# Performance work log

Measured on AMD Instinct MI355X. Metric: run time of the kernel, lower is better.

Reference implementation:

```python
"""Hybrid parallel-branch backbone block for a diffusion / flow-matching generator over latent tokens.

Inputs:
  x      (BATCH, SEQ, D_MODEL)      noisy latent tokens, flattened GRID_W-wide latent grid
  c      (BATCH, D_MODEL)           per-sample conditioning vector (timestep + pooled condition)
  ctx    (BATCH, CTX_LEN, D_MODEL)  context tokens (un-noised prefix of the same trunk)
  c_ctx  (D_MODEL,)                 learned constant modulation vector for context tokens
  plus per-layer weights stacked over DEPTH.
Output:
  (BATCH, SEQ, D_MODEL) latent stream after DEPTH layers and a final RMSNorm.

Each layer is one adaLN-modulated pre-norm mixer sub-layer. A single combined input projection
feeds two parallel token mixers (A: grouped-query attention with per-head q/k RMSNorm and 2-D axial
rotary positions; B: FNet 2-D Fourier mixing per channel group), each with a Mamba-style SiLU gate
path; each branch is projected to D_MODEL, the branches are merged with per-channel sigmoid gates
computed from the input, and one output projection feeds a gated residual add.
"""
import jax, jax.numpy as jnp
from jax import lax

D_MODEL = 2048
BATCH = 4
SEQ = 2048
DEPTH = 2

CTX_LEN = 256
GRID_W = 64
HEAD_DIM = 128
ATT_W = (3 * D_MODEL) // 4
N_Q_HEADS = ATT_W // HEAD_DIM
N_KV_HEADS = 4
Q_PER_KV = N_Q_HEADS // N_KV_HEADS
KV_W = N_KV_HEADS * HEAD_DIM
FNET_W = D_MODEL // 4
N_FNET_GROUPS = 4
FNET_GROUP = FNET_W // N_FNET_GROUPS
ROPE_THETA = 10000.0
ROPE_AXIS_DIM = HEAD_DIM // 2
ROPE_NFREQ = ROPE_AXIS_DIM // 2
Q_BLOCK = 128
EPS = 1e-6

OFF_Q = 0
OFF_K = OFF_Q + ATT_W
OFF_V = OFF_K + KV_W
OFF_ZA = OFF_V + KV_W
OFF_UB = OFF_ZA + ATT_W
OFF_ZB = OFF_UB + FNET_W
OFF_GA = OFF_ZB + FNET_W
OFF_GB = OFF_GA + D_MODEL
IN_W = OFF_GB + D_MODEL
R_ZA = 0
R_UB = OFF_UB - OFF_ZA
R_ZB = OFF_ZB - OFF_ZA
R_GA = OFF_GA - OFF_ZA
R_GB = OFF_GB - OFF_ZA


def _rmsnorm(x, g):
    xf = x.astype(jnp.float32)
    y = xf * lax.rsqrt(jnp.mean(xf * xf, axis=-1, keepdims=True) + EPS)
    return (y * g.astype(jnp.float32)).astype(x.dtype)


def _modulate(h, shift, scale):
    return h * (1 + scale) + shift


def _heads(p, lo, n_heads):
    b, n, _ = p.shape
    return p[..., lo:lo + n_heads * HEAD_DIM].reshape(b, n, n_heads, HEAD_DIM)


def _axial_rope_tables(n_tokens):
    rows = n_tokens // GRID_W
    row_pos = jnp.repeat(jnp.arange(rows, dtype=jnp.float32), GRID_W)
    col_pos = jnp.tile(jnp.arange(GRID_W, dtype=jnp.float32), rows)
    inv = ROPE_THETA ** (-jnp.arange(ROPE_NFREQ, dtype=jnp.float32) / ROPE_NFREQ)
    ang = jnp.stack([row_pos[:, None] * inv, col_pos[:, None] * inv], axis=1)
    return jnp.cos(ang), jnp.sin(ang)


def _rope(x, cos, sin):
    b, n, h, _ = x.shape
    xf = x.astype(jnp.float32).reshape(b, n, h, 2, 2, ROPE_NFREQ)
    x1, x2 = xf[..., 0, :], xf[..., 1, :]
    cc, ss = cos[None, :, None], sin[None, :, None]
    out = jnp.stack([x1 * cc - x2 * ss, x2 * cc + x1 * ss], axis=-2)
    return out.reshape(b, n, h, HEAD_DIM).astype(x.dtype)


def _attention(q, k, v):
    b, n = q.shape[:2]
    nblk = n // Q_BLOCK
    qb = q.reshape(b, nblk, Q_BLOCK, N_KV_HEADS, Q_PER_KV, HEAD_DIM).transpose(1, 0, 2, 3, 4, 5)

    def block(qi):
        s = jnp.einsum('bqhgd,bkhd->bhgqk', qi, k, preferred_element_type=jnp.float32)
        w = jax.nn.softmax(s, axis=-1).astype(v.dtype)
        return jnp.einsum('bhgqk,bkhd->bqhgd', w, v)

    o = lax.map(block, qb)
    return o.transpose(1, 0, 2, 3, 4, 5).reshape(b, n, ATT_W)


def _fourier_mix(u):
    b, n, _ = u.shape
    ug = u.astype(jnp.float32).reshape(b, n, N_FNET_GROUPS, FNET_GROUP)
    y = jnp.fft.fftn(ug, axes=(1, 3), norm="ortho").real
    return y.reshape(b, n, FNET_W).astype(u.dtype)


def _merge(p_rest, attn, w_pa, w_pb, w_o):
    z_a = p_rest[..., R_ZA:R_UB]
    u_b = p_rest[..., R_UB:R_ZB]
    z_b = p_rest[..., R_ZB:R_GA]
    g_a = jax.nn.sigmoid(p_rest[..., R_GA:R_GB])
    g_b = jax.nn.sigmoid(p_rest[..., R_GB:])
    y_a = (attn * jax.nn.silu(z_a)) @ w_pa
    y_b = (_fourier_mix(u_b) * jax.nn.silu(z_b)) @ w_pb
    return (g_a * y_a + g_b * y_b) @ w_o


def setup_inputs(seed: int = 0) -> dict:
    key = jax.random.key(seed)
    ks = jax.random.split(key, 16)
    f32 = jnp.float32
    nrm = lambda k, shape, s: jax.random.normal(k, shape, f32) * s
    return {
        "x": nrm(ks[0], (BATCH, SEQ, D_MODEL), 1.0),
        "c": nrm(ks[1], (BATCH, D_MODEL), 1.0),
        "ctx": nrm(ks[2], (BATCH, CTX_LEN, D_MODEL), 1.0),
        "c_ctx": nrm(ks[3], (D_MODEL,), 1.0),
        "w_ada": nrm(ks[4], (DEPTH, D_MODEL, 3 * D_MODEL), D_MODEL ** -0.5),
        "b_ada": nrm(ks[5], (DEPTH, 3 * D_MODEL), 0.01),
        "norm_g": 1.0 + nrm(ks[6], (DEPTH, D_MODEL), 0.01),
        "w_in": nrm(ks[7], (DEPTH, D_MODEL, IN_W), D_MODEL ** -0.5),
        "q_norm_g": 1.0 + nrm(ks[8], (DEPTH, HEAD_DIM), 0.01),
        "k_norm_g": 1.0 + nrm(ks[9], (DEPTH, HEAD_DIM), 0.01),
        "w_proj_a": nrm(ks[10], (DEPTH, ATT_W, D_MODEL), ATT_W ** -0.5),
        "w_proj_b": nrm(ks[11], (DEPTH, FNET_W, D_MODEL), FNET_W ** -0.5),
        "w_out": nrm(ks[12], (DEPTH, D_MODEL, D_MODEL), D_MODEL ** -0.5),
        "final_g": 1.0 + nrm(ks[13], (D_MODEL,), 0.01),
    }


def reference(x, c, ctx, c_ctx, w_ada, b_ada, norm_g, w_in, q_norm_g, k_norm_g,
              w_proj_a, w_proj_b, w_out, final_g):
    n_lat = x.shape[1]
    cos, sin = _axial_rope_tables(n_lat)
    q_scale = HEAD_DIM ** -0.5
    silu_c = jax.nn.silu(c)
    silu_cc = jax.nn.silu(c_ctx)
    xs, cs = x, ctx
    for l in range(DEPTH):
        last = l == DEPTH - 1
        w_l = w_in[l]
        shift, scale, gate = jnp.split(silu_c @ w_ada[l] + b_ada[l], 3, axis=-1)
        shift_c, scale_c, gate_c = jnp.split(silu_cc @ w_ada[l] + b_ada[l], 3, axis=-1)
        h = _modulate(_rmsnorm(xs, norm_g[l]), shift[:, None], scale[:, None])
        hc = _modulate(_rmsnorm(cs, norm_g[l]), shift_c, scale_c)

        pc_kv = hc @ w_l[:, OFF_K:OFF_ZA]
        kc = _rmsnorm(_heads(pc_kv, 0, N_KV_HEADS), k_norm_g[l])
        vc = _heads(pc_kv, KV_W, N_KV_HEADS)

        p = h @ w_l
        q = _rope(_rmsnorm(_heads(p, OFF_Q, N_Q_HEADS), q_norm_g[l]), cos, sin) * q_scale
        k = _rope(_rmsnorm(_heads(p, OFF_K, N_KV_HEADS), k_norm_g[l]), cos, sin)
        v = _heads(p, OFF_V, N_KV_HEADS)
        attn = _attention(q, jnp.concatenate([k, kc], axis=1), jnp.concatenate([v, vc], axis=1))
        y = _merge(p[..., OFF_ZA:], attn, w_proj_a[l], w_proj_b[l], w_out[l])
        new_xs = xs + gate[:, None] * y

        if not last:
            qc = _rmsnorm(_heads(hc @ w_l[:, OFF_Q:OFF_K], 0, N_Q_HEADS), q_norm_g[l]) * q_scale
            attn_c = _attention(qc, kc, vc)
            yc = _merge(hc @ w_l[:, OFF_ZA:], attn_c, w_proj_a[l], w_proj_b[l], w_out[l])
            cs = cs + gate_c * yc
        xs = new_xs
    return _rmsnorm(xs, final_g)
```

## Files before the change

### kernel.hip

```cpp
#include <hip/hip_runtime.h>
#include <hip/hip_cooperative_groups.h>
#include <cstdio>
#include <cstdint>
namespace cg = cooperative_groups;

#ifndef MK_ONE_LAUNCH
#define MK_ONE_LAUNCH 1
#endif
#ifndef MK_XCD_BAR
#define MK_XCD_BAR 1
#endif
#ifndef PROBE_REP
#define PROBE_REP (-1)
#endif
#define NREP(k) ((k) == PROBE_REP ? 2 : 1)


#define LAS __attribute__((address_space(3)))
typedef unsigned short bf16_t;
typedef short bf16x8 __attribute__((ext_vector_type(8)));
typedef short s16x4 __attribute__((ext_vector_type(4)));
typedef float f32x4 __attribute__((ext_vector_type(4)));
typedef float f32x16 __attribute__((ext_vector_type(16)));
typedef unsigned u32x4 __attribute__((ext_vector_type(4)));
// ... 29 lines not shown
constexpr size_t WS_AB = 361 * MiB;
constexpr size_t WS_ACAT = 370 * MiB;
constexpr size_t WS_MM = 406 * MiB;
constexpr size_t WS_CS1 = 442 * MiB;
constexpr size_t WS_PART = 450 * MiB;
constexpr size_t WS_END = 514 * MiB;

constexpr int LDS_BYTES = 147456;
constexpr int LDS_X = 131072;
constexpr int LDS_MISC = 131072 + 8192;
constexpr int CW_CTXCNT = 3520;
constexpr size_t CTL_ZERO_BYTES = 16384;

__device__ __forceinline__ unsigned cvt_pk_bf16(float lo, float hi) { unsigned r; asm volatile("v_cvt_pk_bf16_f32 %0, %1, %2" : "=v"(r) : "v"(lo), "v"(hi)); return r; }
__device__ __forceinline__ float bf_lo(unsigned w) { return __uint_as_float(w << 16); }
__device__ __forceinline__ float bf_hi(unsigned w) { return __uint_as_float(w & 0xffff0000u); }
__device__ __forceinline__ float bf2f(bf16_t v) { return __uint_as_float((unsigned)v << 16); }
__device__ __forceinline__ unsigned f2bf(float f) { unsigned u = __builtin_bit_cast(unsigned, f); return (u + 0x7fffu + ((u >> 16) & 1u)) >> 16; }
__device__ __forceinline__ float sigmoidf_(float x) { return __builtin_amdgcn_rcpf(1.f + __builtin_amdgcn_exp2f(-1.4426950408889634f * x)); }
__device__ __forceinline__ int ufl(int v) { return __builtin_amdgcn_readfirstlane(v); }
__device__ __forceinline__ size_t ufl64(size_t v) { const unsigned lo = __builtin_amdgcn_readfirstlane((unsigned)v), hi = __builtin_amdgcn_readfirstlane((unsigned)(v >> 32)); return ((size_t)hi << 32) | lo; }
__device__ __forceinline__ float wave_sum(float v) {
#pragma unroll
    for (int o = 1; o < 64; o <<= 1) v += __shfl_xor(v, o);
    return v;
}

namespace pg8 {
constexpr int BM = 256, BK = 64, HALF = 128, HTB = HALF * BK * 2, STAGE_BYTES = 8 * HTB;
__host__ __device__ __forceinline__ int lds_byte(int r, int c) { const int st = (r >> 4) * 2 + (c >> 5), rr = r & 15, cc = c & 31, ob = rr * 64 + cc * 2; return st * 1024 + (ob ^ (((ob >> 9) & 1) << 5)); }
__host__ __device__ __forceinline__ void stage_rc(int b, int& R, int& C) { const int st = b / 1024, sb = b % 1024, swz = sb ^ (((sb >> 9) & 1) << 5); R = (st >> 1) * 16 + swz / 64; C = (st & 1) * 32 + (swz % 64) / 2; }
__host__ __device__ __forceinline__ int perm32(int rho) { const int n = rho >> 4, i = rho & 15; return 8 * (i >> 2) + 4 * n + (i & 3); }

struct Unit { int kind, pm, pn, nt; const char* a; const char* b; };

__device__ __forceinline__ void tile_decode(int L, int nM, int nN, int& pm, int& pn) {
    const int nwg = nM * nN; int wgid = L;
    { const int q = nwg / 8, r = nwg % 8, xcd = wgid % 8, off = wgid / 8; wgid = (xcd < r ? xcd * (q + 1) : r * (q + 1) + (xcd - r) * q) + off; }
    const int nig = 8 * nN, gid = wgid / nig, fm = gid * 8, gsz = (nM - fm) < 8 ? (nM - fm) : 8;
    pm = fm + ((wgid % nig) % gsz); pn = (wgid % nig) / gsz;
}

template <class Epi, class Sched>
__device__ __forceinline__ void gemm_phase(LAS unsigned char* lds, const int K, const Sched& S, const Epi& E) {
    int tid = threadIdx.x; asm volatile("" : "+v"(tid));
    const int wid = __builtin_amdgcn_readfirstlane(tid >> 6), lane = tid & 63, wr = wid >> 2, wc = wid & 3, fr = lane & 15, fq = lane >> 4;
    unsigned voffA[2], voffB[2];
#pragma unroll
    for (int i = 0; i < 2; ++i) { int R, C; stage_rc(tid * 16 + i * 8192, R, C); const int Rb = (R & ~31) + perm32(R & 31);
        voffA[i] = (unsigned)(R * K + C) * 2u; voffB[i] = (unsigned)(Rb * K + C) * 2u; }
    const size_t kstep = (size_t)(BK * 2);
    const size_t hstep = (size_t)HALF * K * 2;
    const unsigned ldsw = (unsigned)wid * 1024u;
    const int aoff = lds_byte(wr * 64 + fr, fq * 8), boff = lds_byte(wc * 32 + fr, fq * 8);
#define PG8_SA(b, h) (((b) * 2 + (h)) * HTB)
#define PG8_SB(b, h) ((4 + (b) * 2 + (h)) * HTB)
#define PG8_STAGE(bufoff, gbase, voff) do { _Pragma("unroll") for (int _i = 0; _i < 2; ++_i) \
        __builtin_amdgcn_global_load_lds((const unsigned*)((const char*)(gbase) + (voff)[_i]), (LAS unsigned*)(lds + (bufoff) + ldsw + _i * 8192), 16, 0, 0); } while (0)
#define PG8_LDA(dst, b, h) do { _Pragma("unroll") for (int m = 0; m < 4; ++m) _Pragma("unroll") for (int k = 0; k < 2; ++k) dst[m][k] = *(const LAS bf16x8*)(lds + PG8_SA(b, h) + aoff + m * 2048 + k * 1024); } while (0)
#define PG8_LDB(dst, b, h) do { _Pragma("unroll") for (int n = 0; n < 2; ++n) _Pragma("unroll") for (int k = 0; k < 2; ++k) dst[n][k] = *(const LAS bf16x8*)(lds + PG8_SB(b, h) + boff + n * 2048 + k * 1024); } while (0)
#define PG8_MMA(ai, bj, At, Bt) do { __builtin_amdgcn_s_setprio(1); _Pragma("unroll") for (int m = 0; m < 4; ++m) _Pragma("unroll") for (int n = 0; n < 2; ++n) _Pragma("unroll") for (int k = 0; k < 2; ++k) \
        acc[ai][bj][m][n] = __builtin_amdgcn_mfma_f32_16x16x32_bf16(Bt[n][k], At[m][k], acc[ai][bj][m][n], 0, 0, 0); __builtin_amdgcn_s_setprio(0); } while (0)
#define PG8_WAIT_V(n) asm volatile("s_waitcnt vmcnt(" #n ")" ::: "memory")
#define PG8_WAIT_L(n) asm volatile("s_waitcnt lgkmcnt(" #n ")" ::: "memory")
#define PG8_BAR __builtin_amdgcn_s_barrier()
#define PG8_SCHED __builtin_amdgcn_sched_barrier(0)
    Unit cur, nxt; int ui = 0;
    if (!S.next(0, cur)) return;
    f32x4 acc[2][2][4][2];
#pragma unroll
    for (int a = 0; a < 2; ++a)
#pragma unroll
        for (int b = 0; b < 2; ++b)
#pragma unroll
            for (int m = 0; m < 4; ++m)
#pragma unroll
                for (int n = 0; n < 2; ++n) acc[a][b][m][n] = (f32x4){0.f, 0.f, 0.f, 0.f};
    bf16x8 At[4][2], B0[2][2], B1[2][2];
    const char* cA = cur.a; const char* cB = cur.b;
    PG8_STAGE(PG8_SB(0, 0), cB, voffB); PG8_STAGE(PG8_SB(0, 1), cB + hstep, voffB); PG8_STAGE(PG8_SA(0, 0), cA, voffA); PG8_STAGE(PG8_SA(0, 1), cA + hstep, voffA);
    if (wr == 1) PG8_BAR;
    PG8_WAIT_V(2); PG8_BAR;
    PG8_STAGE(PG8_SB(1, 0), cB + kstep, voffB); PG8_STAGE(PG8_SA(1, 0), cA + kstep, voffA); PG8_STAGE(PG8_SB(1, 1), cB + hstep + kstep, voffB);
    PG8_WAIT_V(6); PG8_BAR;
    for (;;) {
        const bool has_next = S.next(ui + 1, nxt);
        const char* nA = has_next ? nxt.a : cA; const char* nB = has_next ? nxt.b : cB;
        const int nt = cur.nt;
        for (int t = 0; t < nt; t += 2) {
            if constexpr (Epi::HAS_MID) { if (t == Epi::MID_T) E.mid(acc, cur, wr, wc, fr, fq); }
            const bool last = (t == nt - 2);
            const char* a1 = cA + (size_t)(t + 1) * kstep;
            const char* a2 = last ? nA : cA + (size_t)(t + 2) * kstep; const char* b2 = last ? nB : cB + (size_t)(t + 2) * kstep;
            const char* a3 = a2 + kstep; const char* b3 = b2 + kstep;
            PG8_LDB(B0, 0, 0); PG8_LDB(B1, 0, 1); PG8_SCHED; PG8_LDA(At, 0, 0); PG8_STAGE(PG8_SA(1, 1), a1 + hstep, voffA);
            PG8_WAIT_V(8); PG8_WAIT_L(0); PG8_BAR; PG8_MMA(0, 0, At, B0); PG8_MMA(0, 1, At, B1); PG8_BAR; PG8_SCHED;
            PG8_LDA(At, 0, 1); PG8_STAGE(PG8_SB(0, 0), b2, voffB); PG8_STAGE(PG8_SB(0, 1), b2 + hstep, voffB); PG8_STAGE(PG8_SA(0, 0), a2, voffA);
            PG8_WAIT_V(8); PG8_WAIT_L(0); PG8_BAR; PG8_MMA(1, 0, At, B0); PG8_MMA(1, 1, At, B1); PG8_BAR; PG8_SCHED;
            PG8_LDB(B0, 1, 0); PG8_LDB(B1, 1, 1); PG8_SCHED; PG8_LDA(At, 1, 0); PG8_STAGE(PG8_SA(0, 1), a2 + hstep, voffA);
            PG8_WAIT_V(8); PG8_WAIT_L(0); PG8_BAR; PG8_MMA(0, 0, At, B0); PG8_MMA(0, 1, At, B1); PG8_BAR; PG8_SCHED;
            PG8_LDA(At, 1, 1); PG8_STAGE(PG8_SB(1, 0), b3, voffB); PG8_STAGE(PG8_SB(1, 1), b3 + hstep, voffB); PG8_STAGE(PG8_SA(1, 0), a3, voffA);
            PG8_WAIT_V(8); PG8_WAIT_L(0); PG8_BAR; PG8_MMA(1, 0, At, B0); PG8_MMA(1, 1, At, B1); PG8_BAR; PG8_SCHED;
        }
        if (wr == 0) PG8_BAR;
        E(acc, cur, wr, wc, fr, fq);
        if (!has_next) break;
#pragma unroll
        for (int a = 0; a < 2; ++a)
#pragma unroll
            for (int b = 0; b < 2; ++b)
#pragma unroll
                for (int m = 0; m < 4; ++m)
#pragma unroll
                    for (int n = 0; n < 2; ++n) acc[a][b][m][n] = (f32x4){0.f, 0.f, 0.f, 0.f};
        cur = nxt; cA = nA; cB = nB; ++ui;
        if (wr == 1) PG8_BAR;
    }
    PG8_WAIT_V(0);
    PG8_BAR;
#undef PG8_SA
#undef PG8_SB
#undef PG8_STAGE
#undef PG8_LDA
#undef PG8_LDB
#undef PG8_MMA
#undef PG8_WAIT_V
#undef PG8_WAIT_L
#undef PG8_BAR
#undef PG8_SCHED
}

typedef const f32x4 (&AccRef)[2][2][4][2];

__device__ __forceinline__ void epi_act(AccRef acc, bf16_t* O, int ld, int act, int wr, int wc, int fr, int fq) {
#pragma unroll
    for (int ai = 0; ai < 2; ++ai)
#pragma unroll
        for (int m = 0; m < 4; ++m) { bf16_t* rowp = O + (size_t)(ai * HALF + wr * 64 + m * 16 + fr) * ld + wc * 32 + 8 * fq;
#pragma unroll
            for (int bj = 0; bj < 2; ++bj) { f32x4 v0 = acc[ai][bj][m][0], v1 = acc[ai][bj][m][1];
                if (act != 0) {
#pragma unroll
                    for (int e = 0; e < 4; ++e) { const float s0 = sigmoidf_(v0[e]), s1 = sigmoidf_(v1[e]); v0[e] = act == 1 ? v0[e] * s0 : s0; v1[e] = act == 1 ? v1[e] * s1 : s1; } }
                u32x4 w; w.x = cvt_pk_bf16(v0[0], v0[1]); w.y = cvt_pk_bf16(v0[2], v0[3]); w.z = cvt_pk_bf16(v1[0], v1[1]); w.w = cvt_pk_bf16(v1[2], v1[3]);
                *(u32x4*)(rowp + bj * HALF) = w; }
            if (m & 1) asm volatile("" ::: "memory"); }
}
// ... 22 lines not shown
                const float rstd = __builtin_amdgcn_rsqf(((part[0] + part[1]) + (part[2] + part[3])) * (1.f / 128.f) + EPS);
                const f32x4 x1 = acc[ai][bj][m][0] * rstd * g1, x2 = acc[ai][bj][m][1] * rstd * g2; float o1[4], o2[4];
#pragma unroll
                for (int e = 0; e < 4; ++e) { o1[e] = x1[e] * co[e] - x2[e] * si[e]; o2[e] = x2[e] * co[e] + x1[e] * si[e]; }
                u32x4 w; w.x = cvt_pk_bf16(o1[0], o1[1]); w.y = cvt_pk_bf16(o1[2], o1[3]); w.z = cvt_pk_bf16(o2[0], o2[1]); w.w = cvt_pk_bf16(o2[2], o2[3]);
                *(u32x4*)(O + (size_t)rowl * ld + bj * HALF + wc * 32 + 8 * fq) = w; }
            asm volatile("" ::: "memory"); }
}
__device__ __forceinline__ void epi_mul(AccRef acc, bf16_t* O, int ldo, const bf16_t* A1, int ld, int wr, int wc, int fr, int fq) {
#pragma unroll
    for (int ai = 0; ai < 2; ++ai)
#pragma unroll
        for (int m = 0; m < 4; ++m) { const int rl = ai * HALF + wr * 64 + m * 16 + fr, cl = wc * 32 + 8 * fq;
#pragma unroll
            for (int bj = 0; bj < 2; ++bj) { const u32x4 q1 = *(const u32x4*)(A1 + (size_t)rl * ld + cl + bj * HALF);
                f32x4 v0 = acc[ai][bj][m][0], v1 = acc[ai][bj][m][1];
                v0[0] *= bf_lo(q1.x); v0[1] *= bf_hi(q1.x); v0[2] *= bf_lo(q1.y); v0[3] *= bf_hi(q1.y); v1[0] *= bf_lo(q1.z); v1[1] *= bf_hi(q1.z); v1[2] *= bf_lo(q1.w); v1[3] *= bf_hi(q1.w);
                u32x4 w; w.x = cvt_pk_bf16(v0[0], v0[1]); w.y = cvt_pk_bf16(v0[2], v0[3]); w.z = cvt_pk_bf16(v1[0], v1[1]); w.w = cvt_pk_bf16(v1[2], v1[3]);
                *(u32x4*)(O + (size_t)rl * ldo + cl + bj * HALF) = w; }
            if (m == 3) asm volatile("" ::: "memory"); }
}
__device__ __forceinline__ void epi_ratio(f32x4 (&acc)[2][2][4][2], const bf16_t* GAo, const bf16_t* GBo, int wr, int wc, int fr, int fq) {
#pragma unroll
    for (int ai = 0; ai < 2; ++ai)
#pragma unroll
        for (int m = 0; m < 4; ++m) { const size_t ro = (size_t)(ai * HALF + wr * 64 + m * 16 + fr) * DM + wc * 32 + 8 * fq;
#pragma unroll
            for (int bj = 0; bj < 2; ++bj) { const u32x4 qa = *(const u32x4*)(GAo + ro + bj * HALF), qb = *(const u32x4*)(GBo + ro + bj * HALF);
                f32x4& v0 = acc[ai][bj][m][0]; f32x4& v1 = acc[ai][bj][m][1];
                v0[0] *= bf_lo(qb.x) * __builtin_amdgcn_rcpf(bf_lo(qa.x)); v0[1] *= bf_hi(qb.x) * __builtin_amdgcn_rcpf(bf_hi(qa.x));
                v0[2] *= bf_lo(qb.y) * __builtin_amdgcn_rcpf(bf_lo(qa.y)); v0[3] *= bf_hi(qb.y) * __builtin_amdgcn_rcpf(bf_hi(qa.y));
                v1[0] *= bf_lo(qb.z) * __builtin_amdgcn_rcpf(bf_lo(qa.z)); v1[1] *= bf_hi(qb.z) * __builtin_amdgcn_rcpf(bf_hi(qa.z));
                v1[2] *= bf_lo(qb.w) * __builtin_amdgcn_rcpf(bf_lo(qa.w)); v1[3] *= bf_hi(qb.w) * __builtin_amdgcn_rcpf(bf_hi(qa.w)); }
            if (m == 3) asm volatile("" ::: "memory"); }
}
template <bool IN_BF>
__device__ __forceinline__ void epi_res(AccRef acc, bf16_t* O, const void* Xin, const float* gate, int wr, int wc, int fr, int fq) {
    f32x4 gv[2][2];
#pragma unroll
    for (int bj = 0; bj < 2; ++bj)
#pragma unroll
        for (int n = 0; n < 2; ++n) gv[bj][n] = *(const f32x4*)(gate + bj * HALF + wc * 32 + 8 * fq + 4 * n);
#pragma unroll
    for (int ai = 0; ai < 2; ++ai)
#pragma unroll
        for (int m = 0; m < 4; ++m) { const size_t ro = (size_t)(ai * HALF + wr * 64 + m * 16 + fr) * DM + wc * 32 + 8 * fq;
#pragma unroll
            for (int bj = 0; bj < 2; ++bj) { const size_t off = ro + bj * HALF; f32x4 x0, x1;
                if (IN_BF) { const u32x4 q = *(const u32x4*)((const bf16_t*)Xin + off); x0 = (f32x4){bf_lo(q.x), bf_hi(q.x), bf_lo(q.y), bf_hi(q.y)}; x1 = (f32x4){bf_lo(q.z), bf_hi(q.z), bf_lo(q.w), bf_hi(q.w)}; }
                else { x0 = *(const f32x4*)((const float*)Xin + off); x1 = *(const f32x4*)((const float*)Xin + off + 4); }
                const f32x4 o0 = x0 + gv[bj][0] * acc[ai][bj][m][0], o1 = x1 + gv[bj][1] * acc[ai][bj][m][1];
                u32x4 w; w.x = cvt_pk_bf16(o0[0], o0[1]); w.y = cvt_pk_bf16(o0[2], o0[3]); w.z = cvt_pk_bf16(o1[0], o1[1]); w.w = cvt_pk_bf16(o1[2], o1[3]);
                *(u32x4*)(O + off) = w; }
            if (m == 3) asm volatile("" ::: "memory"); }
}
__device__ __forceinline__ void epi_res_final(f32x4 (&acc)[2][2][4][2], const bf16_t* Xin, const float* gate, float* Fo, const float* fg, float* slots, unsigned* cnt, int pn, LAS float* PL, int wr, int wc, int fr, int fq) {
    int tid = threadIdx.x; asm volatile("" : "+v"(tid));
    const int wid = __builtin_amdgcn_readfirstlane(tid >> 6), lane = tid & 63;
    {   f32x4 gv[2][2];
#pragma unroll
        for (int bj = 0; bj < 2; ++bj)
#pragma unroll
            for (int n = 0; n < 2; ++n) gv[bj][n] = *(const f32x4*)(gate + bj * HALF + wc * 32 + 8 * fq + 4 * n);
#pragma unroll
        for (int ai = 0; ai < 2; ++ai)
#pragma unroll
// ... 80 lines not shown
                else { O = (bf16_t*)(ws + WS_UTC) + ((size_t)((pn - 32) * 512 + chb)) * 512 + cs * 256; ld = 512; } }
            else if (pn < 10) { const int kvrow0 = pm < 32 ? pm * 256 + (pm >> 3) * 256 : (pm - 32) * KEYS + SEQ; O = (bf16_t*)(ws + WS_V) + (size_t)kvrow0 * 512 + (pn - 8) * 256; ld = 512; }
            else if (pn < 16) { O = (bf16_t*)(ws + WS_ZA) + (size_t)pm * 256 * 1536 + (pn - 10) * 256; ld = 1536; act = 1; }
            else if (pn < 22) { O = (bf16_t*)(ws + WS_ZB) + (size_t)pm * 256 * 512 + (pn - 20) * 256; ld = 512; act = 1; }
            else if (pn < 30) { O = (bf16_t*)(ws + WS_GA) + (size_t)pm * 256 * 2048 + (pn - 22) * 256; ld = 2048; act = 2; }
            else { O = (bf16_t*)(ws + WS_GB) + (size_t)pm * 256 * 2048 + (pn - 30) * 256; ld = 2048; act = 2; }
            pg8::epi_act(acc, O, ld, act, wr, wc, fr, fq);
        }
    }
};
struct GridSched {
    int G, c, nM, nN, nt; const char* A; const char* B; size_t astep, bstep;
    __device__ __forceinline__ bool next(int i, pg8::Unit& u) const {
        const int L = i * G + c; if (L >= nM * nN) return false;
        int pm, pn; pg8::tile_decode(L, nM, nN, pm, pn); pm = ufl(pm); pn = ufl(pn); u.kind = 0; u.nt = nt; u.pm = pm; u.pn = pn; u.a = A + (size_t)pm * astep; u.b = B + (size_t)pn * bstep; return true;
    }
};
struct FnSched {
    int G, c, cu0, nunits, ntn, nt; const char* A; const char* B; size_t astep, bstep, bbatch; int row_base, rows_per_b;
    __device__ __forceinline__ bool next(int i, pg8::Unit& u) const {
        const int L = ufl(i * G + ((c - cu0 + 4 * G) % G)); if (L >= nunits) return false;
        const int pn = L & 1, pmn = ufl((L >> 1) % ntn), b = ufl((L >> 1) / ntn);
        u.kind = 0; u.nt = nt; u.pm = row_base + b * rows_per_b + pmn * 256;   u.pn = pn; u.a = A + (size_t)pmn * astep; u.b = B + (size_t)b * bbatch + (size_t)pn * bstep; return true;
    }
};
struct FnEpi {
    static constexpr bool HAS_MID = false; static constexpr int MID_T = 0;
    bf16_t* ACAT; const bf16_t* ZB;
    __device__ __forceinline__ void operator()(pg8::AccRef acc, const pg8::Unit& u, int wr, int wc, int fr, int fq) const {
        asm volatile("" : "+v"(fr), "+v"(fq));
        pg8::epi_mul(acc, ACAT + (size_t)u.pm * DM + u.pn * 256, DM, ZB + (size_t)u.pm * 512 + u.pn * 256, 512, wr, wc, fr, fq);
    }
};
struct M1Epi {
    static constexpr bool HAS_MID = true; static constexpr int MID_T = 8;
    bf16_t* MMo; const bf16_t* GA; const bf16_t* GB;
    __device__ __forceinline__ void mid(f32x4 (&acc)[2][2][4][2], const pg8::Unit& u, int wr, int wc, int fr, int fq) const {
        asm volatile("" : "+v"(fr), "+v"(fq));
        const size_t o = (size_t)u.pm * 256 * DM + u.pn * 256; pg8::epi_ratio(acc, GA + o, GB + o, wr, wc, fr, fq);
    }
    __device__ __forceinline__ void operator()(pg8::AccRef acc, const pg8::Unit& u, int wr, int wc, int fr, int fq) const {
        asm volatile("" : "+v"(fr), "+v"(fq));
        const size_t o = (size_t)u.pm * 256 * DM + u.pn * 256; pg8::epi_mul(acc, MMo + o, DM, GA + o, DM, wr, wc, fr, fq);
    }
};
struct CtxM1Sched {
    int cq; const char* A; const char* B;
    __device__ __forceinline__ bool next(int i, pg8::Unit& u) const {
        if (i > 0 || cq < 0 || cq >= 32) return false;
        u.kind = 0; u.nt = 32; u.pm = 32 + (cq >> 3); u.pn = cq & 7; u.a = A + (size_t)u.pm * MiB; u.b = B + (size_t)u.pn * MiB; return true;
    }
};
struct FoldSched {
    int G, c; const char* Tt; const char* Wub;
    __device__ __forceinline__ bool next(int i, pg8::Unit& u) const {
        const int L = i * G + c; if (L >= 64) return false;
        int two = 2; asm volatile("" : "+s"(two));
        u.kind = 0; u.nt = two; u.pm = L >> 3; u.pn = L & 7; u.a = Tt; u.b = Wub + (size_t)(L >> 3) * (512 * 1024) + (size_t)(L & 7) * 65536; return true;
    }
};
struct FoldEpi {
    static constexpr bool HAS_MID = false; static constexpr int MID_T = 0;
    unsigned char* ws;
    __device__ __forceinline__ void operator()(pg8::AccRef acc, const pg8::Unit& u, int wr, int wc, int fr, int fq) const {
        asm volatile("" : "+v"(fr), "+v"(fq));
        const int l2 = u.pm >> 2, g = u.pm & 3; bf16_t* WT = (bf16_t*)(ws + WS_WIN + (size_t)l2 * 38 * MiB) + (size_t)(4096 + g * 128) * DM + u.pn * 256;
#pragma unroll
        for (int ai = 0; ai < 2; ++ai)
#pragma unroll
            for (int m = 0; m < 4; ++m) { bf16_t* rowp = WT + (size_t)(ai * 512 + wr * 64 + m * 16 + fr) * DM + wc * 32 + 8 * fq;
#pragma unroll
                for (int bj = 0; bj < 2; ++bj) { const f32x4 v0 = acc[ai][bj][m][0], v1 = acc[ai][bj][m][1];
                    u32x4 w; w.x = cvt_pk_bf16(v0[0], v0[1]); w.y = cvt_pk_bf16(v0[2], v0[3]); w.z = cvt_pk_bf16(v1[0], v1[1]); w.w = cvt_pk_bf16(v1[2], v1[3]);
                    *(u32x4*)(rowp + bj * 128) = w; } }
    }
};
struct OSched {
    int G, c, nctx; const char* A; const char* B;
    __device__ __forceinline__ bool next(int i, pg8::Unit& u) const {
        const int L = i * G + c;
        if (L < 256) { int pm, pn; pg8::tile_decode(L, 32, 8, pm, pn); pm = ufl(pm); pn = ufl(pn); u.kind = 0; u.nt = 32; u.pm = pm; u.pn = pn; u.a = A + (size_t)pm * MiB; u.b = B + (size_t)pn * MiB; return true; }
        const int s = L - 256; if (s >= nctx) return false;
        const int ch = s & 3, pn = (s >> 2) & 7, pm = 32 + (s >> 5);
        u.kind = 1 + ch; u.nt = 8; u.pm = pm; u.pn = pn; u.a = A + (size_t)pm * MiB + ch * 1024; u.b = B + (size_t)pn * MiB + ch * 1024; return true;
    }
};
struct ResEpi {
    static constexpr bool HAS_MID = false; static constexpr int MID_T = 0;
    bf16_t* out; const void* xin; int in_bf; float* cs_out; const float* gate; int fuse; float* fout; const float* fg; unsigned char* ctl; LAS float* PL;
    __device__ __forceinline__ void operator()(f32x4 (&acc)[2][2][4][2], const pg8::Unit& u, int wr, int wc, int fr, int fq) const {
        if (fuse && u.kind == 0) { asm volatile("" : "+v"(fr), "+v"(fq)); const int pm = u.pm, pn = u.pn; const size_t o = (size_t)pm * 256 * DM + pn * 256;
            pg8::epi_res_final(acc, (const bf16_t*)xin + o, gate + (size_t)(pm >> 3) * 6144 + pn * 256, fout + o, fg + pn * 256, (float*)(ctl + 65536) + (size_t)pm * 256 * 8, (unsigned*)ctl + 4096 + 64 * pm, pn, PL, wr, wc, fr, fq); }
        else (*this)((pg8::AccRef)acc, u, wr, wc, fr, fq);
    }
    bf16_t* out_;
    __device__ __forceinline__ void operator()(pg8::AccRef acc, const pg8::Unit& u, int wr, int wc, int fr, int fq) const {
        asm volatile("" : "+v"(fr), "+v"(fq));
        const int pm = u.pm, pn = u.pn;
        if (u.kind == 0) { const size_t o = (size_t)pm * 256 * DM + pn * 256; const float* gt = gate + (size_t)(pm >> 3) * 6144 + pn * 256;
            if (in_bf) pg8::epi_res<true>(acc, out + o, (const bf16_t*)xin + o, gt, wr, wc, fr, fq); else pg8::epi_res<false>(acc, out + o, (const float*)xin + o, gt, wr, wc, fr, fq); }
        else { bf16_t* O = (bf16_t*)cs_out + (size_t)(u.kind - 1) * MC * DM + (size_t)(pm - 32) * 256 * DM + pn * 256; const float* gt = gate + (size_t)4 * 6144 + pn * 256;
#pragma unroll
            for (int bj = 0; bj < 2; ++bj) { const f32x4 g0 = *(const f32x4*)(gt + bj * 128 + wc * 32 + 8 * fq), g1 = *(const f32x4*)(gt + bj * 128 + wc * 32 + 8 * fq + 4);
#pragma unroll
                for (int ai = 0; ai < 2; ++ai)
#pragma unroll
                    for (int m = 0; m < 4; ++m) { const f32x4 v0 = g0 * acc[ai][bj][m][0], v1 = g1 * acc[ai][bj][m][1];
                        u32x4 w; w.x = cvt_pk_bf16(v0[0], v0[1]); w.y = cvt_pk_bf16(v0[2], v0[3]); w.z = cvt_pk_bf16(v1[0], v1[1]); w.w = cvt_pk_bf16(v1[2], v1[3]);
                        *(u32x4*)(O + (size_t)(ai * 128 + wr * 64 + m * 16 + fr) * DM + bj * 128 + wc * 32 + 8 * fq) = w; } }
        }
    }
};

namespace att {
constexpr int D = 128, NW = 8, QBLK = 32, KVBLK = 64;
constexpr float SCALE = 0.088388347648318440f;
constexpr float THR = 8.f;
constexpr int LDQ = 1536, LDK = 512, LDZ = 1536, LDO = 2048;
constexpr size_t SHM_V = KVBLK * D * 2, SHM_K = KVBLK * D * 2, SHM_ATTN = 2 * SHM_V + 2 * SHM_K + NW * 64 * 4;
#define KSWZ(row, colB) ((row) * 256 + ((colB) ^ (((row) & 7) << 4)))
#define SBAR() __builtin_amdgcn_sched_barrier(0)
__device__ __forceinline__ int crow(int r, int hi) { return (r & 3) + 8 * (r >> 2) + 4 * hi; }
__device__ __forceinline__ unsigned cvtpk(float lo, float hi) { unsigned r; asm volatile("v_cvt_pk_bf16_f32 %0, %1, %2" : "=v"(r) : "v"(lo), "v"(hi)); return r; }
__device__ __forceinline__ void partialSM(f32x16& p0, f32x16& p1, float& m_reg, float& mn, float& alpha) {
  constexpr float C = SCALE * 1.4426950408889634f;
  float pmax = p0[0]; for (int r = 1; r < 16; ++r) pmax = fmaxf(pmax, p0[r]); for (int r = 0; r < 16; ++r) pmax = fmaxf(pmax, p1[r]);
  { auto rr = __builtin_amdgcn_permlane32_swap(__float_as_uint(pmax), __float_as_uint(pmax), false, false);
    pmax = fmaxf(__uint_as_float(rr[0]), __uint_as_float(rr[1])); }
  if (__builtin_expect(__all(pmax - m_reg <= THR / SCALE), 1)) { mn = m_reg; alpha = 1.f; }
  else { mn = fmaxf(m_reg, pmax); alpha = __builtin_amdgcn_exp2f((m_reg - mn) * C); m_reg = mn; }
  float mnC = -mn * C;
  for (int r = 0; r < 16; ++r) p0[r] = fmaf(p0[r], C, mnC); for (int r = 0; r < 16; ++r) p1[r] = fmaf(p1[r], C, mnC);
  for (int r = 0; r < 16; ++r) p0[r] = __builtin_amdgcn_exp2f(p0[r]);
}
__device__ __forceinline__ void finishSM(f32x16& p0, f32x16& p1, float alpha, float& l_reg, bf16x8& pa0, bf16x8& pa1, bf16x8& pa2, bf16x8& pa3) {
  for (int r = 0; r < 16; ++r) p1[r] = __builtin_amdgcn_exp2f(p1[r]);
  float ps = 0; for (int r = 0; r < 16; ++r) ps += p0[r]; for (int r = 0; r < 16; ++r) ps += p1[r];
  { auto rr = __builtin_amdgcn_permlane32_swap(__float_as_uint(ps), __float_as_uint(ps), false, false);
    ps = __uint_as_float(rr[0]) + __uint_as_float(rr[1]); }
  l_reg = l_reg * alpha + ps;
#define PK4(P, BASE, OUT) do { unsigned a0 = cvtpk(P[BASE + 0], P[BASE + 1]), a1 = cvtpk(P[BASE + 2], P[BASE + 3]);   \
    unsigned b0 = cvtpk(P[BASE + 4], P[BASE + 5]), b1 = cvtpk(P[BASE + 6], P[BASE + 7]);                              \
// ... 308 lines not shown
    }
    SEAM(0);

    const bool handoff = (G == 256 && hi - lo > 1);
    const bool fuse_final = (G == 256 && hi - lo > 1);
    for (int l = 0; l < 2; ++l) {
        const int P = 1 + 5 * l;
        const float* modl = MOD + (size_t)l * 5 * 6144;
        const int nM = l == 0 ? 36 : 32;
        for (int rep = 0; rep < NREP(P + 0); ++rep)
        if (IN(P)) {
            int lane = tid & 63; asm volatile("" : "+v"(lane));
            const float* xs = x; const float* cs = ctx; const float* PART = (const float*)(ws + WS_PART); const float* gn = norm_g + l * DM;
            const bool foldcu = (l == 0 && G == 256);
            const int r0 = foldcu ? (vcu >= 64 ? (vcu - 64) * 8 + wave : MT) : gw, rstep = foldcu ? 192 * 8 : NGW;
            const bool nbal = (l == 1 && G == 256);
            const int kmax = nbal ? 5 : (r0 < MT ? (MT - r0 + rstep - 1) / rstep : 0);
            for (int k = 0; k < kmax; ++k) {
                int r;
                if (nbal) { if (gw < 1024) { if (k == 4) continue; r = k == 0 ? ML + gw : gw + (k - 1) * 1024; } else r = 3072 + (gw - 1024) + k * 1024; }
                else r = r0 + k * rstep;
                const float* src = r < ML ? xs + (size_t)r * DM : cs + (size_t)(r - ML) * DM;
                const float* mrow = modl + (size_t)(r < ML ? (r >> 11) : 4) * 6144;
                f32x4 v[8]; float ss = 0.f;
#pragma unroll
                for (int j = 0; j < 8; ++j) v[j] = (f32x4){0.f, 0.f, 0.f, 0.f};
                if (!(l == 1 && r < ML)) {
#pragma unroll
                    for (int j = 0; j < 8; ++j) v[j] = *(const f32x4*)(src + j * 256 + lane * 4); }
                else {
#pragma unroll
                    for (int j = 0; j < 8; ++j) { const u32x2 q = *(const u32x2*)(XS + (size_t)r * DM + j * 256 + lane * 4); v[j] = (f32x4){bf_lo(q.x), bf_hi(q.x), bf_lo(q.y), bf_hi(q.y)}; } }
                if (l == 1 && r >= ML) {
                    const bf16_t* pp = (const bf16_t*)PART + (size_t)(r - ML) * DM + lane * 4;
#pragma unroll
                    for (int ch = 0; ch < 4; ++ch)
#pragma unroll
                        for (int j = 0; j < 8; ++j) { const u32x2 q = *(const u32x2*)(pp + (size_t)ch * MC * DM + j * 256); v[j] += (f32x4){bf_lo(q.x), bf_hi(q.x), bf_lo(q.y), bf_hi(q.y)}; } }
#pragma unroll
                for (int j = 0; j < 8; ++j) ss += (v[j][0] * v[j][0] + v[j][1] * v[j][1]) + (v[j][2] * v[j][2] + v[j][3] * v[j][3]);
                const float rstd = __builtin_amdgcn_rsqf(wave_sum(ss) * (1.f / DM) + EPS);
#pragma unroll
                for (int j = 0; j < 8; ++j) { const int col = j * 256 + lane * 4; const f32x4 g = *(const f32x4*)(gn + col), sh = *(const f32x4*)(mrow + col), sl = *(const f32x4*)(mrow + 2048 + col);
                    const f32x4 h = (v[j] * rstd * g) * (sl + 1.f) + sh; u32x2 w; w.x = cvt_pk_bf16(h[0], h[1]); w.y = cvt_pk_bf16(h[2], h[3]);
                    *(u32x2*)(Hb + (size_t)r * DM + col) = w; }
            }
            if (l == 0) {
                __syncthreads();
                FoldSched S; S.G = G; S.c = vcu; S.Tt = (const char*)(ws + WS_TT); S.Wub = (const char*)(ws + WS_WUB);
                FoldEpi E; E.ws = ws; pg8::gemm_phase(lds, 128, S, E);
            }
        }
        SEAM(P);
        for (int rep = 0; rep < NREP(P + 1); ++rep)
        if (IN(P + 1)) {
            G1Sched S; S.Gq = G; S.cq = cb; S.nM = nM; S.nA = nM * 18; S.n1 = 4 * nM; S.n2 = l == 0 ? 0 : 16; S.Lbase = 0;
            S.split = (l == 0 && G == 256) ? 1 : 0;
            { const int tot = S.nA + S.n1 + S.n2 + nM * 16; S.Lend = (l == 0 && G == 256) ? 1280 : tot; }
            S.H = (const char*)Hb; S.W = (const char*)(ws + WS_WIN + (size_t)l * 38 * MiB);
            G1Epi E; E.ws = ws; E.qg = q_norm_g + l * 128; E.kg = k_norm_g + l * 128; E.X = (LAS float*)(lds + LDS_X);
            pg8::gemm_phase(lds, DM, S, E);
        }
        SEAM(P + 1);
        for (int rep = 0; rep < NREP(P + 2); ++rep)
        if (IN(P + 2)) {
            const int nun = l == 0 ? 384 + 48 : 384;
#ifndef NO_ATT
            const int astride = (l == 1 && G == 256) ? 192 : G;
            const bool ctxm1 = (l == 0 && G == 256 && hi - lo > 1);
            const int nk = ctxm1 ? 3 : (nun + astride - 1) / astride + 1;
            for (int k = 0; k < nk; ++k) {
// ... 16 lines not shown
                }
            }
#endif
            __syncthreads();
#ifndef NO_FN
            { FnSched S; S.G = G; S.c = vcu; S.cu0 = G >= 256 ? 192 : 0; S.nunits = 64; S.ntn = 8; S.nt = 64; S.A = (const char*)DM2K; S.B = (const char*)UT; S.astep = 2 * MiB; S.bstep = 2 * MiB; S.bbatch = 4 * MiB; S.row_base = 0; S.rows_per_b = SEQ;
              FnEpi E; E.ACAT = ACAT; E.ZB = ZB; pg8::gemm_phase(lds, 4096, S, E); }
            if (l == 0) { FnSched S; S.G = G; S.c = vcu; S.cu0 = G >= 256 ? 176 : 0; S.nunits = 8; S.ntn = 1; S.nt = 8; S.A = (const char*)DM256; S.B = (const char*)UTC; S.astep = 0; S.bstep = MiB / 4; S.bbatch = MiB / 2; S.row_base = ML; S.rows_per_b = CTX;
              FnEpi E; E.ACAT = ACAT; E.ZB = ZB; pg8::gemm_phase(lds, 512, S, E); }
#endif
            if (ctxm1 && vcu >= 176 && vcu < 184) {
                asm volatile("s_waitcnt vmcnt(0)" ::: "memory"); __syncthreads();
                if (tid == 0) { __builtin_amdgcn_fence(__ATOMIC_RELEASE, "agent"); asm volatile("s_waitcnt vmcnt(0)" ::: "memory");
                    (void)__hip_atomic_fetch_add((unsigned*)ws + CW_CTXCNT, 1u, __ATOMIC_RELAXED, __HIP_MEMORY_SCOPE_AGENT); }
            }
            if (l == 0 && G == 256) {
                G1Sched S; S.Gq = 64; S.cq = (vcu >= 160 && vcu < 176) ? vcu - 160 : (vcu >= 184 && vcu < 192) ? 16 + vcu - 184 : (vcu >= 128 && vcu < 160) ? 24 + vcu - 128 : (vcu >= 176 && vcu < 184) ? 56 + vcu - 176 : -1; S.nM = nM; S.nA = nM * 18; S.n1 = 4 * nM; S.n2 = 0; S.Lbase = 1280; S.Lend = S.nA + S.n1 + nM * 16; S.split = 1;
                S.H = (const char*)Hb; S.W = (const char*)(ws + WS_WIN);
                G1Epi E; E.ws = ws; E.qg = q_norm_g; E.kg = k_norm_g; E.X = (LAS float*)(lds + LDS_X);
                pg8::gemm_phase(lds, DM, S, E);
            }
            if (ctxm1 && vcu >= 128 && vcu < 160) {
                if (tid == 0) { unsigned sp = 0;
                    while (__hip_atomic_load((unsigned*)ws + CW_CTXCNT, __ATOMIC_RELAXED, __HIP_MEMORY_SCOPE_AGENT) < 56u) { __builtin_amdgcn_s_sleep(2); if (++sp > (1u << 22)) break; }
                    __builtin_amdgcn_fence(__ATOMIC_ACQUIRE, "agent"); asm volatile("s_waitcnt vmcnt(0)" ::: "memory"); }
                __syncthreads();
                CtxM1Sched S; S.cq = vcu - 128; S.A = (const char*)ACAT; S.B = (const char*)(ws + WS_WCAT);
                M1Epi E; E.MMo = MM; E.GA = GA; E.GB = GB; pg8::gemm_phase(lds, DM, S, E);
            }
        }
        SEAM(P + 2);
        for (int rep = 0; rep < NREP(P + 3); ++rep)
        if (IN(P + 3)) {
            GridSched S; S.G = G; S.c = cb; S.nM = (l == 0 && G == 256 && hi - lo > 1) ? 32 : nM; S.nN = 8; S.nt = 32; S.A = (const char*)ACAT; S.B = (const char*)(ws + WS_WCAT + (size_t)l * 8 * MiB); S.astep = MiB; S.bstep = MiB;
            M1Epi E; E.MMo = MM; E.GA = GA; E.GB = GB; pg8::gemm_phase(lds, DM, S, E);
            if (handoff) {
                int pm_, pn_; pg8::tile_decode(cb, 32, 8, pm_, pn_); pm_ = ufl(pm_);
                asm volatile("s_waitcnt vmcnt(0)" ::: "memory"); __syncthreads();
                if (tid == 0) { __builtin_amdgcn_fence(__ATOMIC_RELEASE, "agent"); asm volatile("s_waitcnt vmcnt(0)" ::: "memory");
                    (void)__hip_atomic_fetch_add((unsigned*)ws + 6144 + 64 * (l * 32 + pm_), 1u, __ATOMIC_RELAXED, __HIP_MEMORY_SCOPE_AGENT); }
            }
        }
        if (!handoff) SEAM(P + 3);
        for (int rep = 0; rep < NREP(P + 4); ++rep)
        if (IN(P + 4)) {
            if (handoff) {
                int pm_, pn_; pg8::tile_decode(cb, 32, 8, pm_, pn_); pm_ = ufl(pm_);
                if (tid == 0) { unsigned sp = 0;
                    while (__hip_atomic_load((unsigned*)ws + 6144 + 64 * (l * 32 + pm_), __ATOMIC_RELAXED, __HIP_MEMORY_SCOPE_AGENT) < 8u) { __builtin_amdgcn_s_sleep(1); if (++sp > (1u << 22)) break; }
                    __builtin_amdgcn_fence(__ATOMIC_ACQUIRE, "agent"); asm volatile("s_waitcnt vmcnt(0)" ::: "memory"); }
                __syncthreads();
            }
            OSched S; S.G = G; S.c = cb; S.nctx = l == 0 ? 128 : 0; S.A = (const char*)MM; S.B = (const char*)(ws + WS_WO + (size_t)l * 8 * MiB);
            ResEpi E; E.out = XS; E.xin = l == 0 ? (const void*)x : (const void*)XS; E.in_bf = l; E.cs_out = (float*)(ws + WS_PART); E.gate = modl + 4096; E.fuse = (l == 1 && fuse_final) ? 1 : 0; E.fout = out; E.fg = final_g; E.ctl = ws; E.PL = (LAS float*)(lds + LDS_X); pg8::gemm_phase(lds, DM, S, E);
        }
        if (!(l == 1 && fuse_final)) SEAM(P + 4);
    }
    if (IN(11) && !fuse_final) {
        for (int r = gw; r < ML; r += NGW) {
            float* src = out + (size_t)r * DM; f32x4 v[8]; float ss = 0.f;
#pragma unroll
            for (int j = 0; j < 8; ++j) { const u32x2 q = *(const u32x2*)(XS + (size_t)r * DM + j * 256 + lane * 4); v[j] = (f32x4){bf_lo(q.x), bf_hi(q.x), bf_lo(q.y), bf_hi(q.y)};
                ss += (v[j][0] * v[j][0] + v[j][1] * v[j][1]) + (v[j][2] * v[j][2] + v[j][3] * v[j][3]); }
            const float rstd = __builtin_amdgcn_rsqf(wave_sum(ss) * (1.f / DM) + EPS);
#pragma unroll
            for (int j = 0; j < 8; ++j) { const int col = j * 256 + lane * 4; const f32x4 g = *(const f32x4*)(final_g + col); f32x4 o = v[j] * rstd * g;
                *(f32x4*)(src + col) = o; }
// ... 36 lines not shown
```

Baseline: 1.468 ms.

## Split merge GEMM into two K-subunits with accumulator carry and fp32 context partials

The merge GEMM (M1) no longer applies a mid-loop ratio rescale at a fixed k-step. Each tile is now scheduled as two sub-units over different K ranges whose order alternates by tile parity. The accumulator is kept across the pair via a new keep flag, with a rescale epilogue between them and a final multiply-and-store epilogue. Context partial outputs are also written and read as fp32 instead of bf16, trading more bandwidth for precision and removing conversions. The aim is to drop the in-loop mid hook and balance the epilogue work, at the cost of an extra epilogue pass per tile.

```diff
diff --git a/kernel.hip b/kernel.hip
--- a/kernel.hip
+++ b/kernel.hip
@@ -85,7 +85,7 @@
 __host__ __device__ __forceinline__ void stage_rc(int b, int& R, int& C) { const int st = b / 1024, sb = b % 1024, swz = sb ^ (((sb >> 9) & 1) << 5); R = (st >> 1) * 16 + swz / 64; C = (st & 1) * 32 + (swz % 64) / 2; }
 __host__ __device__ __forceinline__ int perm32(int rho) { const int n = rho >> 4, i = rho & 15; return 8 * (i >> 2) + 4 * n + (i & 3); }
 
-struct Unit { int kind, pm, pn, nt; const char* a; const char* b; };
+struct Unit { int kind, pm, pn, nt, keep; const char* a; const char* b; };
 
 __device__ __forceinline__ void tile_decode(int L, int nM, int nN, int& pm, int& pn) {
     const int nwg = nM * nN; int wgid = L;
@@ -118,7 +118,7 @@
 #define PG8_WAIT_L(n) asm volatile("s_waitcnt lgkmcnt(" #n ")" ::: "memory")
 #define PG8_BAR __builtin_amdgcn_s_barrier()
 #define PG8_SCHED __builtin_amdgcn_sched_barrier(0)
-    Unit cur, nxt; int ui = 0;
+    Unit cur, nxt; int ui = 0; cur.keep = 0;
     if (!S.next(0, cur)) return;
     f32x4 acc[2][2][4][2];
 #pragma unroll
@@ -137,6 +137,7 @@
     PG8_STAGE(PG8_SB(1, 0), cB + kstep, voffB); PG8_STAGE(PG8_SA(1, 0), cA + kstep, voffA); PG8_STAGE(PG8_SB(1, 1), cB + hstep + kstep, voffB);
     PG8_WAIT_V(6); PG8_BAR;
     for (;;) {
+        nxt.keep = 0;
         const bool has_next = S.next(ui + 1, nxt);
         const char* nA = has_next ? nxt.a : cA; const char* nB = has_next ? nxt.b : cB;
         const int nt = cur.nt;
@@ -158,6 +159,7 @@
         if (wr == 0) PG8_BAR;
         E(acc, cur, wr, wc, fr, fq);
         if (!has_next) break;
+        if (!nxt.keep) {
 #pragma unroll
         for (int a = 0; a < 2; ++a)
 #pragma unroll
@@ -166,6 +168,7 @@
                 for (int m = 0; m < 4; ++m)
 #pragma unroll
                     for (int n = 0; n < 2; ++n) acc[a][b][m][n] = (f32x4){0.f, 0.f, 0.f, 0.f};
+        }
         cur = nxt; cA = nA; cB = nB; ++ui;
         if (wr == 1) PG8_BAR;
     }
@@ -254,6 +257,24 @@
                 v0[2] *= bf_lo(qb.y) * __builtin_amdgcn_rcpf(bf_lo(qa.y)); v0[3] *= bf_hi(qb.y) * __builtin_amdgcn_rcpf(bf_hi(qa.y));
                 v1[0] *= bf_lo(qb.z) * __builtin_amdgcn_rcpf(bf_lo(qa.z)); v1[1] *= bf_hi(qb.z) * __builtin_amdgcn_rcpf(bf_hi(qa.z));
                 v1[2] *= bf_lo(qb.w) * __builtin_amdgcn_rcpf(bf_lo(qa.w)); v1[3] *= bf_hi(qb.w) * __builtin_amdgcn_rcpf(bf_hi(qa.w)); }
+            if (m == 3) asm volatile("" ::: "memory"); }
+}
+__device__ __forceinline__ void epi_m1(f32x4 (&acc)[2][2][4][2], bf16_t* O, const bf16_t* NUM, const bf16_t* DEN, bool store, int wr, int wc, int fr, int fq) {
+#pragma unroll
+    for (int ai = 0; ai < 2; ++ai)
+#pragma unroll
+        for (int m = 0; m < 4; ++m) { const size_t ro = (size_t)(ai * HALF + wr * 64 + m * 16 + fr) * DM + wc * 32 + 8 * fq;
+#pragma unroll
+            for (int bj = 0; bj < 2; ++bj) { const u32x4 qn = *(const u32x4*)(NUM + ro + bj * HALF);
+                float f[8] = {bf_lo(qn.x), bf_hi(qn.x), bf_lo(qn.y), bf_hi(qn.y), bf_lo(qn.z), bf_hi(qn.z), bf_lo(qn.w), bf_hi(qn.w)};
+                if (DEN) { const u32x4 qd = *(const u32x4*)(DEN + ro + bj * HALF);
+                    const float d[8] = {bf_lo(qd.x), bf_hi(qd.x), bf_lo(qd.y), bf_hi(qd.y), bf_lo(qd.z), bf_hi(qd.z), bf_lo(qd.w), bf_hi(qd.w)};
+#pragma unroll
+                    for (int e = 0; e < 8; ++e) f[e] *= __builtin_amdgcn_rcpf(d[e]); }
+                f32x4& v0 = acc[ai][bj][m][0]; f32x4& v1 = acc[ai][bj][m][1];
+                v0[0] *= f[0]; v0[1] *= f[1]; v0[2] *= f[2]; v0[3] *= f[3]; v1[0] *= f[4]; v1[1] *= f[5]; v1[2] *= f[6]; v1[3] *= f[7];
+                if (store) { u32x4 w; w.x = cvt_pk_bf16(v0[0], v0[1]); w.y = cvt_pk_bf16(v0[2], v0[3]); w.z = cvt_pk_bf16(v1[0], v1[1]); w.w = cvt_pk_bf16(v1[2], v1[3]);
+                    *(u32x4*)(O + ro + bj * HALF) = w; } }
             if (m == 3) asm volatile("" ::: "memory"); }
 }
 template <bool IN_BF>
@@ -400,23 +421,34 @@
         pg8::epi_mul(acc, ACAT + (size_t)u.pm * DM + u.pn * 256, DM, ZB + (size_t)u.pm * 512 + u.pn * 256, 512, wr, wc, fr, fq);
     }
 };
+__device__ __forceinline__ void m1_sub(pg8::Unit& u, int pm, int pn, int sub, int odd, const char* A, const char* B) {
+    const bool ybpart = (sub == 0) != (odd != 0);
+    u.pm = pm; u.pn = pn; u.nt = ybpart ? 8 : 24; const size_t ko = ybpart ? 0 : 1024;
+    u.a = A + (size_t)pm * MiB + ko; u.b = B + (size_t)pn * MiB + ko; u.keep = sub; u.kind = sub * 2 + odd;
+}
+struct M1Sched {
+    int G, c, nM; const char* A; const char* B;
+    __device__ __forceinline__ bool next(int i, pg8::Unit& u) const {
+        const int L = (i >> 1) * G + c; if (L >= nM * 8) return false;
+        int pm, pn; pg8::tile_decode(L, nM, 8, pm, pn); m1_sub(u, ufl(pm), ufl(pn), i & 1, c & 1, A, B); return true;
+    }
+};
 struct M1Epi {
-    static constexpr bool HAS_MID = true; static constexpr int MID_T = 8;
+    static constexpr bool HAS_MID = false; static constexpr int MID_T = 0;
     bf16_t* MMo; const bf16_t* GA; const bf16_t* GB;
-    __device__ __forceinline__ void mid(f32x4 (&acc)[2][2][4][2], const pg8::Unit& u, int wr, int wc, int fr, int fq) const {
+    __device__ __forceinline__ void operator()(f32x4 (&acc)[2][2][4][2], const pg8::Unit& u, int wr, int wc, int fr, int fq) const {
         asm volatile("" : "+v"(fr), "+v"(fq));
-        const size_t o = (size_t)u.pm * 256 * DM + u.pn * 256; pg8::epi_ratio(acc, GA + o, GB + o, wr, wc, fr, fq);
-    }
-    __device__ __forceinline__ void operator()(pg8::AccRef acc, const pg8::Unit& u, int wr, int wc, int fr, int fq) const {
-        asm volatile("" : "+v"(fr), "+v"(fq));
-        const size_t o = (size_t)u.pm * 256 * DM + u.pn * 256; pg8::epi_mul(acc, MMo + o, DM, GA + o, DM, wr, wc, fr, fq);
+        const size_t o = (size_t)u.pm * 256 * DM + u.pn * 256;
+        const bool odd = u.kind & 1, fin = u.kind >= 2;
+        const bf16_t* num = (fin ? (odd ? GB : GA) : (odd ? GA : GB)) + o; const bf16_t* den = fin ? nullptr : (odd ? GB : GA) + o;
+        pg8::epi_m1(acc, MMo + o, num, den, fin, wr, wc, fr, fq);
     }
 };
 struct CtxM1Sched {
     int cq; const char* A; const char* B;
     __device__ __forceinline__ bool next(int i, pg8::Unit& u) const {
-        if (i > 0 || cq < 0 || cq >= 32) return false;
-        u.kind = 0; u.nt = 32; u.pm = 32 + (cq >> 3); u.pn = cq & 7; u.a = A + (size_t)u.pm * MiB; u.b = B + (size_t)u.pn * MiB; return true;
+        if (i > 1 || cq < 0 || cq >= 32) return false;
+        m1_sub(u, 32 + (cq >> 3), cq & 7, i, cq & 1, A, B); return true;
     }
 };
 struct FoldSched {
@@ -467,15 +499,15 @@
         const int pm = u.pm, pn = u.pn;
         if (u.kind == 0) { const size_t o = (size_t)pm * 256 * DM + pn * 256; const float* gt = gate + (size_t)(pm >> 3) * 6144 + pn * 256;
             if (in_bf) pg8::epi_res<true>(acc, out + o, (const bf16_t*)xin + o, gt, wr, wc, fr, fq); else pg8::epi_res<false>(acc, out + o, (const float*)xin + o, gt, wr, wc, fr, fq); }
-        else { bf16_t* O = (bf16_t*)cs_out + (size_t)(u.kind - 1) * MC * DM + (size_t)(pm - 32) * 256 * DM + pn * 256; const float* gt = gate + (size_t)4 * 6144 + pn * 256;
-#pragma unroll
-            for (int bj = 0; bj < 2; ++bj) { const f32x4 g0 = *(const f32x4*)(gt + bj * 128 + wc * 32 + 8 * fq), g1 = *(const f32x4*)(gt + bj * 128 + wc * 32 + 8 * fq + 4);
-#pragma unroll
-                for (int ai = 0; ai < 2; ++ai)
-#pragma unroll
-                    for (int m = 0; m < 4; ++m) { const f32x4 v0 = g0 * acc[ai][bj][m][0], v1 = g1 * acc[ai][bj][m][1];
-                        u32x4 w; w.x = cvt_pk_bf16(v0[0], v0[1]); w.y = cvt_pk_bf16(v0[2], v0[3]); w.z = cvt_pk_bf16(v1[0], v1[1]); w.w = cvt_pk_bf16(v1[2], v1[3]);
-                        *(u32x4*)(O + (size_t)(ai * 128 + wr * 64 + m * 16 + fr) * DM + bj * 128 + wc * 32 + 8 * fq) = w; } }
+        else { float* O = cs_out + (size_t)(u.kind - 1) * MC * DM + (size_t)(pm - 32) * 256 * DM + pn * 256; const float* gt = gate + (size_t)4 * 6144 + pn * 256;
+#pragma unroll
+            for (int bj = 0; bj < 2; ++bj)
+#pragma unroll
+                for (int n = 0; n < 2; ++n) { const f32x4 gv = *(const f32x4*)(gt + bj * 128 + wc * 32 + 8 * fq + 4 * n);
+#pragma unroll
+                    for (int ai = 0; ai < 2; ++ai)
+#pragma unroll
+                        for (int m = 0; m < 4; ++m) *(f32x4*)(O + (size_t)(ai * 128 + wr * 64 + m * 16 + fr) * DM + bj * 128 + wc * 32 + 8 * fq + 4 * n) = gv * acc[ai][bj][m][n]; }
         }
     }
 };
@@ -850,11 +882,11 @@
 #pragma unroll
                     for (int j = 0; j < 8; ++j) { const u32x2 q = *(const u32x2*)(XS + (size_t)r * DM + j * 256 + lane * 4); v[j] = (f32x4){bf_lo(q.x), bf_hi(q.x), bf_lo(q.y), bf_hi(q.y)}; } }
                 if (l == 1 && r >= ML) {
-                    const bf16_t* pp = (const bf16_t*)PART + (size_t)(r - ML) * DM + lane * 4;
+                    const float* pp = PART + (size_t)(r - ML) * DM + lane * 4;
 #pragma unroll
                     for (int ch = 0; ch < 4; ++ch)
 #pragma unroll
-                        for (int j = 0; j < 8; ++j) { const u32x2 q = *(const u32x2*)(pp + (size_t)ch * MC * DM + j * 256); v[j] += (f32x4){bf_lo(q.x), bf_hi(q.x), bf_lo(q.y), bf_hi(q.y)}; } }
+                        for (int j = 0; j < 8; ++j) v[j] += *(const f32x4*)(pp + (size_t)ch * MC * DM + j * 256); }
 #pragma unroll
                 for (int j = 0; j < 8; ++j) ss += (v[j][0] * v[j][0] + v[j][1] * v[j][1]) + (v[j][2] * v[j][2] + v[j][3] * v[j][3]);
                 const float rstd = __builtin_amdgcn_rsqf(wave_sum(ss) * (1.f / DM) + EPS);
@@ -937,7 +969,7 @@
         SEAM(P + 2);
         for (int rep = 0; rep < NREP(P + 3); ++rep)
         if (IN(P + 3)) {
-            GridSched S; S.G = G; S.c = cb; S.nM = (l == 0 && G == 256 && hi - lo > 1) ? 32 : nM; S.nN = 8; S.nt = 32; S.A = (const char*)ACAT; S.B = (const char*)(ws + WS_WCAT + (size_t)l * 8 * MiB); S.astep = MiB; S.bstep = MiB;
+            M1Sched S; S.G = G; S.c = cb; S.nM = (l == 0 && G == 256 && hi - lo > 1) ? 32 : nM; S.A = (const char*)ACAT; S.B = (const char*)(ws + WS_WCAT + (size_t)l * 8 * MiB);
             M1Epi E; E.MMo = MM; E.GA = GA; E.GB = GB; pg8::gemm_phase(lds, DM, S, E);
             if (handoff) {
                 int pm_, pn_; pg8::tile_decode(cb, 32, 8, pm_, pn_); pm_ = ufl(pm_);
```

After: 1.464 ms. Within noise of the previous version (-0.3%).
